# Optimization experiments

Measured on AMD Instinct MI355X. Metric: run time of the kernel, lower is better.

The kernel has to match this reference:

```python
import jax, jax.numpy as jnp
from jax import lax
import numpy as np

D_MODEL = 1024
BATCH = 8
SEQ = 2048
DEPTH = 4
DEC_BATCH = 128
DEC_SEQ = 8

D_MIX = D_MODEL
A_HEADS = 4
A_WIDTH = D_MIX // 4
A_HEAD_DIM = A_WIDTH // A_HEADS
CHUNK = 128
B_WIDTH = D_MIX // 4
CONV_B = 3
C_WIDTH = D_MIX // 2
SSM_HEAD_DIM = 64
SSM_HEADS = C_WIDTH // SSM_HEAD_DIM
SSM_GROUPS = 2
SSM_HPG = SSM_HEADS // SSM_GROUPS
D_STATE = 128
CONV_C = 4
SSD_CHUNK = 128
SSM_CONV_DIM = C_WIDTH + 2 * SSM_GROUPS * D_STATE
D_FF = 4 * D_MODEL
EPS = 1e-5
D_IN = 2 * A_WIDTH + 3 * B_WIDTH + C_WIDTH + SSM_CONV_DIM + SSM_HEADS


def rmsnorm(x, g):
    xf = x.astype(jnp.float32)
    y = xf * lax.rsqrt(jnp.mean(xf * xf, axis=-1, keepdims=True) + EPS)
    return (y * g.astype(jnp.float32)).astype(x.dtype)


def causal_dwconv(inp, prev, w, b=None):
    K = w.shape[0]
    T = inp.shape[1]
    full = jnp.concatenate([prev.astype(inp.dtype), inp], axis=1)
    out = full[:, 0:T] * w[0]
    for k in range(1, K):
        out = out + full[:, k:k + T] * w[k]
    if b is not None:
        out = out + b
    return out, full[:, T:]


def chunk_mlp(u, v, w_s, b_s):
    bsz, T, _ = u.shape
    n_c = -(-T // CHUNK)
    pad = n_c * CHUNK - T
    vp = jnp.pad(v, ((0, 0), (0, pad), (0, 0))).reshape(bsz, n_c, CHUNK, A_HEADS, A_HEAD_DIM)
    mask = jnp.tril(jnp.ones((CHUNK, CHUNK), dtype=bool))
    wm = jnp.where(mask[None], w_s, jnp.zeros((), w_s.dtype))
    s = jnp.einsum('hts,bcshe->bcthe', wm, vp) + jnp.transpose(b_s)[None, None, :, :, None]
    s = s.reshape(bsz, n_c * CHUNK, A_WIDTH)[:, :T]
    return u * s


def ssd(x, dt, A, Bm, Cm, h0):
    bsz, T = x.shape[0], x.shape[1]
    L = min(SSD_CHUNK, T)
    n_c = -(-T // L)
    pad = n_c * L - T
    padt = lambda a: jnp.pad(a, [(0, 0), (0, pad)] + [(0, 0)] * (a.ndim - 2))
    xs = padt(x).reshape(bsz, n_c, L, SSM_GROUPS, SSM_HPG, SSM_HEAD_DIM)
    dts = padt(dt).reshape(bsz, n_c, L, SSM_GROUPS, SSM_HPG)
    Bs = padt(Bm).reshape(bsz, n_c, L, SSM_GROUPS, D_STATE)
    Cs = padt(Cm).reshape(bsz, n_c, L, SSM_GROUPS, D_STATE)
    a = dts * A.reshape(SSM_GROUPS, SSM_HPG)
    cum = jnp.cumsum(a, axis=2)
    tril = jnp.tril(jnp.ones((L, L), dtype=bool))[None, None, :, :, None, None]
    seg = cum[:, :, :, None] - cum[:, :, None, :]
    decay = jnp.exp(jnp.where(tril, seg, -jnp.inf))
    cb = jnp.einsum('bctgn,bcsgn->bctsg', Cs, Bs)
    wts = cb[..., None] * decay * dts[:, :, None]
    y_diag = jnp.einsum('bctsgk,bcsgkp->bctgkp', wts, xs)
    decay_end = jnp.exp(cum[:, :, -1:] - cum)
    states = jnp.einsum('bcsgn,bcsgk,bcsgkp->bcgkpn', Bs, decay_end * dts, xs)
    chunk_decay = jnp.exp(cum[:, :, -1])

    def step(h, inp):
        st, dec = inp
        return dec[..., None, None] * h + st, h

    h_init = h0.reshape(bsz, SSM_GROUPS, SSM_HPG, SSM_HEAD_DIM, D_STATE)
    h_final, h_starts = lax.scan(step, h_init,
                                 (jnp.moveaxis(states, 1, 0), jnp.moveaxis(chunk_decay, 1, 0)))
    h_starts = jnp.moveaxis(h_starts, 0, 1)
    y_off = jnp.einsum('bctgn,bcgkpn->bctgkp', Cs, h_starts) * jnp.exp(cum)[..., None]
    y = (y_diag + y_off).reshape(bsz, n_c * L, SSM_HEADS, SSM_HEAD_DIM)[:, :T]
    return y, h_final.reshape(bsz, SSM_HEADS, SSM_HEAD_DIM, D_STATE)


def layer(x, conv_prev, sconv_prev, ssm_prev, g1, w_in, w_s, b_s, conv_w, sconv_w, sconv_b,
          dt_bias, a_log, d_skip, ssm_norm, w_out, g2, w_ff1, w_ff2):
    bsz, T, _ = x.shape
    h = rmsnorm(x, g1)
    proj = h @ w_in
    cuts = np.cumsum([A_WIDTH, A_WIDTH, B_WIDTH, B_WIDTH, B_WIDTH, C_WIDTH, SSM_CONV_DIM])
    u, v, bgate, cgate, hb, z, xbc, dt_raw = jnp.split(proj, cuts, axis=-1)

    u = jax.nn.gelu(u, approximate=False)
    v = jax.nn.gelu(v, approximate=False)
    ya = chunk_mlp(u, v, w_s, b_s)
    v_rows = v[:, ((T - 1) // CHUNK) * CHUNK:]

    conv_out, conv_new = causal_dwconv(cgate * hb, conv_prev, conv_w)
    yb = bgate * conv_out

    xbc_c, sconv_new = causal_dwconv(xbc, sconv_prev, sconv_w, sconv_b)
    xbc_c = jax.nn.silu(xbc_c)
    xs, Bm, Cm = jnp.split(xbc_c, [C_WIDTH, C_WIDTH + SSM_GROUPS * D_STATE], axis=-1)
    xs = xs.reshape(bsz, T, SSM_HEADS, SSM_HEAD_DIM).astype(jnp.float32)
    Bm = Bm.reshape(bsz, T, SSM_GROUPS, D_STATE).astype(jnp.float32)
    Cm = Cm.reshape(bsz, T, SSM_GROUPS, D_STATE).astype(jnp.float32)
    dt = jax.nn.softplus(dt_raw.astype(jnp.float32) + dt_bias.astype(jnp.float32))
    A = -jnp.exp(a_log.astype(jnp.float32))
    y, ssm_new = ssd(xs, dt, A, Bm, Cm, ssm_prev.astype(jnp.float32))
    y = y + d_skip.astype(jnp.float32)[:, None] * xs
    y = y.reshape(bsz, T, C_WIDTH).astype(x.dtype)
    yc = rmsnorm(y * jax.nn.silu(z), ssm_norm)

    x = x + jnp.concatenate([ya, yb, yc], axis=-1) @ w_out
    f = jnp.square(jax.nn.relu(rmsnorm(x, g2) @ w_ff1))
    x = x + f @ w_ff2
    return x, v_rows, conv_new, sconv_new, ssm_new.astype(x.dtype)


def trunk(x, conv0, sconv0, ssm0, norm1, w_in, w_s, b_s, conv_w, ssm_conv_w, ssm_conv_b,
          dt_bias, a_log, d_skip, ssm_norm, w_out, norm2, w_ff1, w_ff2, final_norm):
    vs, cs, scs, ss = [], [], [], []
    for l in range(DEPTH):
        x, v_rows, c_new, sc_new, s_new = layer(
            x, conv0[l], sconv0[l], ssm0[l], norm1[l], w_in[l], w_s[l], b_s[l], conv_w[l],
            ssm_conv_w[l], ssm_conv_b[l], dt_bias[l], a_log[l], d_skip[l], ssm_norm[l],
            w_out[l], norm2[l], w_ff1[l], w_ff2[l])
        vs.append(v_rows); cs.append(c_new); scs.append(sc_new); ss.append(s_new)
    y = rmsnorm(x, final_norm)
    return y, jnp.stack(vs), jnp.stack(cs), jnp.stack(scs), jnp.stack(ss)


def setup_inputs(seed: int = 0) -> dict:
    key = jax.random.key(seed)
    ks = jax.random.split(key, 24)
    nrm = lambda k, shape, s: jax.random.normal(k, shape, jnp.float32) * s
    dt0 = jnp.exp(jax.random.uniform(ks[10], (DEPTH, SSM_HEADS), jnp.float32)
                  * (np.log(0.1) - np.log(0.001)) + np.log(0.001))
    return {
        "x_prompt": nrm(ks[0], (BATCH, SEQ, D_MODEL), 1.0),
        "x_sample": nrm(ks[1], (DEC_BATCH, DEC_SEQ, D_MODEL), 1.0),
        "state_conv": nrm(ks[2], (DEPTH, DEC_BATCH, CONV_B - 1, B_WIDTH), 0.5),
        "state_ssm_conv": nrm(ks[3], (DEPTH, DEC_BATCH, CONV_C - 1, SSM_CONV_DIM), 1.0),
        "state_ssm": nrm(ks[4], (DEPTH, DEC_BATCH, SSM_HEADS, SSM_HEAD_DIM, D_STATE), 0.1),
        "norm1": 1.0 + nrm(ks[5], (DEPTH, D_MODEL), 0.02),
        "w_in": nrm(ks[6], (DEPTH, D_MODEL, D_IN), D_MODEL ** -0.5),
        "w_s": nrm(ks[7], (DEPTH, A_HEADS, CHUNK, CHUNK), CHUNK ** -0.5),
        "b_s": nrm(ks[8], (DEPTH, A_HEADS, CHUNK), 0.1),
        "conv_w": nrm(ks[9], (DEPTH, CONV_B, B_WIDTH), CONV_B ** -0.5),
        "ssm_conv_w": nrm(ks[11], (DEPTH, CONV_C, SSM_CONV_DIM), CONV_C ** -0.5),
        "ssm_conv_b": nrm(ks[12], (DEPTH, SSM_CONV_DIM), 0.02),
        "dt_bias": dt0 + jnp.log(-jnp.expm1(-dt0)),
        "a_log": jnp.log(jax.random.uniform(ks[13], (DEPTH, SSM_HEADS), jnp.float32, 1.0, 16.0)),
        "d_skip": 1.0 + nrm(ks[14], (DEPTH, SSM_HEADS), 0.02),
        "ssm_norm": 1.0 + nrm(ks[15], (DEPTH, C_WIDTH), 0.02),
        "w_out": nrm(ks[16], (DEPTH, D_MIX, D_MODEL), D_MIX ** -0.5),
        "norm2": 1.0 + nrm(ks[17], (DEPTH, D_MODEL), 0.02),
        "w_ff1": nrm(ks[18], (DEPTH, D_MODEL, D_FF), D_MODEL ** -0.5),
        "w_ff2": nrm(ks[19], (DEPTH, D_FF, D_MODEL), D_FF ** -0.5),
        "final_norm": 1.0 + nrm(ks[20], (D_MODEL,), 0.02),
    }


def reference(x_prompt, x_sample, state_conv, state_ssm_conv, state_ssm, norm1, w_in, w_s, b_s,
              conv_w, ssm_conv_w, ssm_conv_b, dt_bias, a_log, d_skip, ssm_norm, w_out, norm2,
              w_ff1, w_ff2, final_norm):
    bp = x_prompt.shape[0]
    dtp = x_prompt.dtype
    conv0 = jnp.zeros((DEPTH, bp, CONV_B - 1, B_WIDTH), dtp)
    sconv0 = jnp.zeros((DEPTH, bp, CONV_C - 1, SSM_CONV_DIM), dtp)
    ssm0 = jnp.zeros((DEPTH, bp, SSM_HEADS, SSM_HEAD_DIM, D_STATE), dtp)
    y_prompt, chunk_v_prompt, conv_prompt, ssm_conv_prompt, ssm_prompt = trunk(
        x_prompt, conv0, sconv0, ssm0, norm1, w_in, w_s, b_s, conv_w, ssm_conv_w, ssm_conv_b,
        dt_bias, a_log, d_skip, ssm_norm, w_out, norm2, w_ff1, w_ff2, final_norm)
    y_sample, chunk_v_sample, conv_sample, ssm_conv_sample, ssm_sample = trunk(
        x_sample, state_conv, state_ssm_conv, state_ssm, norm1, w_in, w_s, b_s, conv_w,
        ssm_conv_w, ssm_conv_b, dt_bias, a_log, d_skip, ssm_norm, w_out, norm2, w_ff1, w_ff2,
        final_norm)
    return (y_prompt, y_sample, chunk_v_prompt, conv_prompt, ssm_conv_prompt, ssm_prompt,
            chunk_v_sample, conv_sample, ssm_conv_sample, ssm_sample)
```

## Files before the change

kernel.hip:

```cpp
#include <hip/hip_runtime.h>
#include <cstdio>
#include <cstdint>

#ifndef MK_ONE_LAUNCH
#define MK_ONE_LAUNCH 1
#endif


template <int K> __device__ __forceinline__ float xswz(float v) { return __builtin_bit_cast(float, __builtin_amdgcn_ds_swizzle(__builtin_bit_cast(int, v), (K << 10) | 0x1f)); }
__device__ __forceinline__ float sum_halves(float v) {
    const unsigned b = __builtin_bit_cast(unsigned, v); unsigned b2 = b; asm volatile("" : "+v"(b2));
    auto r = __builtin_amdgcn_permlane32_swap(b, b2, false, false); unsigned r0 = r[0], r1 = r[1]; asm volatile("" : "+v"(r0), "+v"(r1));
    return __builtin_bit_cast(float, r0) + __builtin_bit_cast(float, r1);
}
__device__ __forceinline__ float softplus_f(float v) {
    const float e = __expf(-fabsf(v));
    const float lg = e < 0.03125f ? e * (1.0f - e * (0.5f - e * (0.33333334f - 0.25f * e))) : __logf(1.0f + e);
    return fmaxf(v, 0.f) + lg;
}

namespace pg8 {
#define PG8_LAS __attribute__((address_space(3)))
typedef unsigned short bf16_t;
typedef short bf16x8 __attribute__((ext_vector_type(8)));
// ... 481 lines not shown
__device__ __forceinline__ void small_gemm_phase(PG8_LAS unsigned char* lds, const bf16_t* A, const bf16_t* Bt, const int K, const int nN, const int n_units, const int first_unit, const int unit_stride, const EpiS& E, const int tid) {
    constexpr int NP = TS / 64, NM = TS == 128 ? 4 : 1, LPS = 2 * NP;
    const int wid = __builtin_amdgcn_readfirstlane(tid >> 6), lane = tid & 63, fr = lane & 15, fq = lane >> 4;
    const int wr = TS == 128 ? (wid >> 2) : 0, wc = TS == 128 ? (wid & 3) : (wid >> 2), mq = wid & 3;
    const int nt = K / BK;
    unsigned voffA[NP], voffB[NP];
#pragma unroll
    for (int i = 0; i < NP; ++i) { int R, C; stage_rc(tid * 16 + i * 8192, R, C); const int Rb = (R & ~31) + perm32(R & 31); voffA[i] = (unsigned)(R * K + C) * 2u; voffB[i] = (unsigned)(Rb * K + C) * 2u; }
    const unsigned ldsw = (unsigned)wid * 1024u;
    const int aoff = TS == 128 ? lds_byte(wr * 64 + fr, fq * 8) : lds_byte(mq * 16 + fr, fq * 8), boff = 16384 + lds_byte(wc * 32 + fr, fq * 8);
#define SM_STAGE(st, kt) do { _Pragma("unroll") for (int _i = 0; _i < NP; ++_i) { \
        __builtin_amdgcn_global_load_lds((const unsigned*)(cA + voffA[_i] + (size_t)(kt) * 128), (PG8_LAS unsigned*)(lds + (st) * SM_STAGE_BYTES + ldsw + _i * 8192), 16, 0, 0); \
        __builtin_amdgcn_global_load_lds((const unsigned*)(cB + voffB[_i] + (size_t)(kt) * 128), (PG8_LAS unsigned*)(lds + (st) * SM_STAGE_BYTES + 16384 + ldsw + _i * 8192), 16, 0, 0); } } while (0)
#define SM_WAIT_V(n) asm volatile("s_waitcnt vmcnt(%0)" :: "n"(n) : "memory")
    for (int u = first_unit; u < n_units; u += unit_stride) {
        const int pm = u / nN, pn = u % nN;
        const char* cA = (const char*)A + (size_t)pm * TS * K * 2; const char* cB = (const char*)Bt + (size_t)pn * TS * K * 2;
        f32x4 acc[NM][2];
#pragma unroll
        for (int m = 0; m < NM; ++m) { acc[m][0] = (f32x4){0.f, 0.f, 0.f, 0.f}; acc[m][1] = (f32x4){0.f, 0.f, 0.f, 0.f}; }
        E.begin(pm, pn, wr, mq, fr);
        asm volatile("s_waitcnt vmcnt(0)" ::: "memory"); __builtin_amdgcn_s_barrier();
        SM_STAGE(0, 0); SM_STAGE(1, 1); SM_STAGE(2, 2);
#pragma unroll 1
        for (int t = 0; t < nt; ++t) {
            if (t + 2 < nt) SM_WAIT_V(2 * LPS); else if (t + 1 < nt) SM_WAIT_V(LPS); else SM_WAIT_V(0);
            __builtin_amdgcn_s_barrier();
            if (t + 3 < nt) SM_STAGE((t + 3) & 3, t + 3);
            if (E.RESCALE) { if (t == 8) E.rescale(acc); }
            const PG8_LAS unsigned char* sb = lds + (t & 3) * SM_STAGE_BYTES;
            bf16x8 Af[NM][2], Bf[2][2];
#pragma unroll
            for (int m = 0; m < NM; ++m)
#pragma unroll
                for (int k = 0; k < 2; ++k) Af[m][k] = *(const PG8_LAS bf16x8*)(sb + aoff + m * 2048 + k * 1024);
#pragma unroll
            for (int n = 0; n < 2; ++n)
#pragma unroll
                for (int k = 0; k < 2; ++k) Bf[n][k] = *(const PG8_LAS bf16x8*)(sb + boff + n * 2048 + k * 1024);
#pragma unroll
            for (int m = 0; m < NM; ++m)
#pragma unroll
                for (int n = 0; n < 2; ++n)
#pragma unroll
                    for (int k = 0; k < 2; ++k) acc[m][n] = __builtin_amdgcn_mfma_f32_16x16x32_bf16(Bf[n][k], Af[m][k], acc[m][n], 0, 0, 0);
        }
        E.store(acc, pm, pn, wr, wc, mq, fr, fq, lds, tid);
    }
    asm volatile("s_waitcnt vmcnt(0)" ::: "memory"); __builtin_amdgcn_s_barrier();
#undef SM_STAGE
#undef SM_WAIT_V
}
struct SEpiFF1 {
    static constexpr bool RESCALE = false;
    bf16_t* O; int ldc; const float* ss; int row_base;
    __device__ __forceinline__ void begin(int, int, int, int, int) const {}
    __device__ __forceinline__ void rescale(f32x4 (&)[4][2]) const {}
    __device__ __forceinline__ void store(const f32x4 (&acc)[4][2], int pm, int pn, int wr, int wc, int, int fr, int fq, PG8_LAS unsigned char*, int) const {
        const size_t r0 = (size_t)row_base + (size_t)pm * 128; bf16_t* Ot = O + (r0 * ldc + (size_t)pn * 128); const float* sst = ss + r0 * 16;
        unsigned rl0 = (unsigned)(wr * 64 + fr), cl0 = (unsigned)(wc * 32 + 8 * fq); asm volatile("" : "+v"(rl0), "+v"(cl0));
        unsigned vo[4]; f32x4 sv[4];
#pragma unroll
        for (int m = 0; m < 4; ++m) vo[m] = ((rl0 + (unsigned)(m * 16)) * 16u + 4u * (unsigned)fq) * 4u;
        ld4_b128(sv, sst, vo);
#pragma unroll
        for (int m = 0; m < 4; ++m) { const unsigned rl = rl0 + (unsigned)(m * 16); const float rs = rstd_from_slots(sv[m]);
            f32x4 v0 = acc[m][0] * rs, v1 = acc[m][1] * rs;
            v0 = __builtin_elementwise_max(v0, (f32x4){0.f, 0.f, 0.f, 0.f}); v1 = __builtin_elementwise_max(v1, (f32x4){0.f, 0.f, 0.f, 0.f}); v0 = v0 * v0; v1 = v1 * v1;
            u32x4 w; w.x = cvt_pk_bf16(v0[0], v0[1]); w.y = cvt_pk_bf16(v0[2], v0[3]); w.z = cvt_pk_bf16(v1[0], v1[1]); w.w = cvt_pk_bf16(v1[2], v1[3]);
            *(u32x4*)(Ot + (rl * (unsigned)ldc + cl0)) = w; }
    }
};
struct SEpiDt {
    static constexpr bool RESCALE = false;
    float* DT; const float* ss; const float* bias; const float* ssx;
    __device__ __forceinline__ void begin(int, int, int, int, int) const {}
    __device__ __forceinline__ void rescale(f32x4 (&)[1][2]) const {}
    __device__ __forceinline__ void store(const f32x4 (&acc)[1][2], int pm, int, int, int wc, int mq, int fr, int fq, PG8_LAS unsigned char*, int) const {
        const size_t r0 = (size_t)pm * 64; unsigned rl = (unsigned)(mq * 16 + fr); asm volatile("" : "+v"(rl));
        float rs;
        if (pm < 256) { f32x4 sv; ld1_b128(sv, ss + r0 * 16, (rl * 16u + 4u * (unsigned)fq) * 4u); rs = rstd_from_slots(sv); }
        else { f32x4 s0, s1; ld2_b128(s0, s1, ssx + (r0 - 16384) * 32, (rl * 32u + 8u * (unsigned)fq) * 4u); rs = rstd_from_slots32(s0, s1); }
        if (wc == 0 && fq == 0) { const f32x4 b0 = *(const f32x4*)bias, b1 = *(const f32x4*)(bias + 4); f32x4 d0, d1;
#pragma unroll
            for (int i = 0; i < 4; ++i) { d0[i] = softplus_f(acc[0][0][i] * rs + b0[i]); d1[i] = softplus_f(acc[0][1][i] * rs + b1[i]); }
            float* dst = DT + (r0 + rl) * 8; *(f32x4*)dst = d0; *(f32x4*)(dst + 4) = d1; }
    }
};
template <bool RS> struct SEpiRes {
    static constexpr bool RESCALE = RS;
    const float* base; float* X; bf16_t* XB; float* ssout; const float* ssg; int row_base;
    mutable float rsl;
    __device__ __forceinline__ void begin(int pm, int, int, int mq, int fr) const {
        if (RS) { f32x2 v; ld1_b64(v, ssg + ((size_t)row_base + (size_t)pm * 64) * 2, (unsigned)(mq * 16 + fr) * 8u); rsl = __builtin_amdgcn_rsqf((v.x + v.y) * (1.0f / 512.0f) + 1e-5f); }
    }
    __device__ __forceinline__ void rescale(f32x4 (&acc)[1][2]) const { acc[0][0] = acc[0][0] * rsl; acc[0][1] = acc[0][1] * rsl; }
    __device__ __forceinline__ void store(const f32x4 (&acc)[1][2], int pm, int pn, int, int wc, int mq, int fr, int fq, PG8_LAS unsigned char* lds, int tid) const {
        const size_t r0 = (size_t)row_base + (size_t)pm * 64, tb = r0 * 1024 + (size_t)pn * 64;
        const float* bt = base + tb; float* Xt = X + tb; bf16_t* XBt = XB + tb;
        unsigned rl = (unsigned)(mq * 16 + fr), cl0 = (unsigned)(wc * 32 + 8 * fq); asm volatile("" : "+v"(rl), "+v"(cl0));
// ... 491 lines not shown
        if ((t & 1) == nh) Yo[(size_t)t * 512] = y;
    }
    const float e7 = sm[16 + 7];
#pragma unroll
    for (int i = 0; i < 16; ++i) H[i] = H[i] * e7;
#pragma unroll
    for (int s2 = 0; s2 < 8; ++s2) { const float cx = sm[24 + s2] * Xs[s2 * 64 + p];
#pragma unroll
        for (int i = 0; i < 16; ++i) H[i] += *(const LAS f32x4*)(Bs + s2 * 128 + 64 * nh + 4 * i) * cx; }
    float* ho = F.out + O_SS + ((size_t)(l * NDB + s) * 8 + h) * 8192 + p * 128 + 64 * nh;
#pragma unroll
    for (int i = 0; i < 16; ++i) *(f32x4*)(ho + 4 * i) = H[i];
}

__device__ __forceinline__ void m2_combined(const Frame& F, int l, int us, int u0) {
    const int tid = F.tid, gq = tid >> 7, tl = tid & 127, p = tl >> 1, nh = tl & 1, u = u0 + gq, s = u >> 3, h = u & 7, g = h >> 2, r0 = s * DSEQ;
    LAS float* base = (LAS float*)F.lds + gq * 2688;
    LAS float* Xs = base;
    LAS float* Bs = Xs + 512;
    LAS float* Cs = Bs + 1024;
    LAS float* cbs = Cs + 1024;
    LAS float* sm = cbs + 64;
    const float* XBCS = (const float*)(F.ws + WS_XBCS); const float* DT = (const float*)(F.ws + WS_DT);
    const float* h0 = F.inp(I_SSM) + ((size_t)(l * NDB + s) * 8 + h) * 8192 + p * 128 + 64 * nh;
    __syncthreads();
    f32x4 H[16];
#pragma unroll
    for (int i = 0; i < 16; ++i) H[i] = *(const f32x4*)(h0 + 4 * i);
    f32x4 xv_, bv_[2], cv_[2]; float dv_[8];
    xv_ = *(const f32x4*)(XBCS + (size_t)(r0 + (tl >> 4)) * 1024 + h * 64 + 4 * (tl & 15));
#pragma unroll
    for (int j = 0; j < 2; ++j) { const int i = tl + 128 * j, t = i >> 5, q = i & 31;
        bv_[j] = *(const f32x4*)(XBCS + (size_t)(r0 + t) * 1024 + 512 + g * 128 + 4 * q); cv_[j] = *(const f32x4*)(XBCS + (size_t)(r0 + t) * 1024 + 768 + g * 128 + 4 * q); }
#pragma unroll
    for (int t2 = 0; t2 < 8; ++t2) dv_[t2] = DT[(size_t)(MP + r0 + t2) * 8 + h];
    const int bh_ = us >> 2, ps_ = 16 * (us & 3) + (tid >> 5), ns_ = 4 * (tid & 31);
    const bf16* SB_ = (const bf16*)(F.ws + WS_SBUF) + ((size_t)bh_ * 16 * 64 + ps_) * 128 + ns_; const float* CD_ = (const float*)(F.ws + WS_CD) + bh_ * 16;
    bf16* HB_ = (bf16*)(F.ws + WS_HB) + ((size_t)bh_ * 16 * 64 + ps_) * 128 + ns_;
    v2u S_[16]; float cd_[16];
#pragma unroll
    for (int c = 0; c < 16; ++c) { S_[c] = *(const v2u*)(SB_ + (size_t)c * 8192); cd_[c] = CD_[c]; }
    const float A = -expf(F.inp(I_ALOG)[l * 8 + h]);
    asm volatile("" ::: "memory");
    {
        f32x4 Hs = (f32x4){0.f, 0.f, 0.f, 0.f};
#pragma unroll
        for (int c = 0; c < 16; ++c) {
            if (c > 0) { v2u o; o.x = pg8::cvt_pk_bf16(Hs.x, Hs.y); o.y = pg8::cvt_pk_bf16(Hs.z, Hs.w); *(v2u*)(HB_ + (size_t)c * 8192) = o; }
            Hs = Hs * cd_[c] + (f32x4){bflo(S_[c].x), bfhi(S_[c].x), bflo(S_[c].y), bfhi(S_[c].y)};
        }
        *(f32x4*)(F.out + O_SP + ((size_t)l * 64 + bh_) * 8192 + ps_ * 128 + ns_) = Hs;
    }
    *(LAS f32x4*)(Xs + 4 * tl) = xv_;
#pragma unroll
    for (int j = 0; j < 2; ++j) { const int i = tl + 128 * j; *(LAS f32x4*)(Bs + 4 * i) = bv_[j]; *(LAS f32x4*)(Cs + 4 * i) = cv_[j]; }
    if (tl < 8) {
        float cs = 0.f, c7 = 0.f, d = 0.f;
#pragma unroll
        for (int t2 = 0; t2 < 8; ++t2) { const float dd = dv_[t2]; c7 += dd * A; if (t2 <= tl) cs += dd * A; if (t2 == tl) d = dd; }
        sm[tl] = d; sm[8 + tl] = cs; sm[16 + tl] = __expf(cs); sm[24 + tl] = __expf(c7 - cs) * d;
    }
    __syncthreads();
    {
        const int t = p >> 3, s2 = p & 7; float a = 0.f;
#pragma unroll
        for (int i = 0; i < 16; ++i) { const f32x4 cv = *(const LAS f32x4*)(Cs + t * 128 + 64 * nh + 4 * i), bv = *(const LAS f32x4*)(Bs + s2 * 128 + 64 * nh + 4 * i); a += (cv.x * bv.x + cv.y * bv.y) + (cv.z * bv.z + cv.w * bv.w); }
        a += xswz<1>(a);
        if (nh == 0) cbs[p] = s2 <= t ? a * __expf(sm[8 + t] - sm[8 + s2]) * sm[s2] : 0.f;
    }
    __syncthreads();
    const float dsk = F.inp(I_DSK)[l * 8 + h];
    float* Yo = (float*)(F.ws + WS_YS) + (size_t)r0 * 512 + h * 64 + p;
#pragma unroll
    for (int t = 0; t < 8; ++t) {
        float a = 0.f;
#pragma unroll
        for (int i = 0; i < 16; ++i) { const f32x4 cv = *(const LAS f32x4*)(Cs + t * 128 + 64 * nh + 4 * i); a += (H[i].x * cv.x + H[i].y * cv.y) + (H[i].z * cv.z + H[i].w * cv.w); }
        a += xswz<1>(a);
        float y = a * sm[16 + t] + dsk * Xs[t * 64 + p];
#pragma unroll
        for (int s2 = 0; s2 <= t; ++s2) y += cbs[t * 8 + s2] * Xs[s2 * 64 + p];
        if ((t & 1) == nh) Yo[(size_t)t * 512] = y;
    }
    const float e7 = sm[16 + 7];
#pragma unroll
    for (int i = 0; i < 16; ++i) H[i] = H[i] * e7;
#pragma unroll
    for (int s2 = 0; s2 < 8; ++s2) { const float cx = sm[24 + s2] * Xs[s2 * 64 + p];
#pragma unroll
        for (int i = 0; i < 16; ++i) H[i] += *(const LAS f32x4*)(Bs + s2 * 128 + 64 * nh + 4 * i) * cx; }
    float* ho = F.out + O_SS + ((size_t)(l * NDB + s) * 8 + h) * 8192 + p * 128 + 64 * nh;
#pragma unroll
    for (int i = 0; i < 16; ++i) *(f32x4*)(ho + 4 * i) = H[i];
}

typedef float f32x2_t __attribute__((ext_vector_type(2))); typedef __bf16 bf16x2_t __attribute__((ext_vector_type(2)));
__device__ __forceinline__ unsigned cvtpk_s(float lo, float hi) { const f32x2_t v = {lo, hi}; const bf16x2_t bb = __builtin_convertvector(v, bf16x2_t); return __builtin_bit_cast(unsigned, bb); }
__device__ __forceinline__ void m3_prompt_unit(const Frame& F, int l, int u) {
    const int g = u & 1, c = (u >> 1) & 15, b = u >> 5, r0 = b * SEQ + c * 128;
    int tid = F.tid, lane = F.lane, w = F.wave;
    LAS float* cumT = (LAS float*)F.lds;
    LAS float* dtT = cumT + 512;
    LAS float* sqp = dtT + 512;
    LAS bf16* Cm = (LAS bf16*)(F.lds + 8192);
    LAS bf16* Bm = Cm + 128 * LDT;
    LAS bf16* XT = Bm + 128 * LDT;
    const bf16* PROJ = (const bf16*)(F.ws + WS_PROJ); bf16* YCAT = (bf16*)(F.ws + WS_YCAT); const bf16* XBCB = (const bf16*)(F.ws + WS_XBCB);
    __syncthreads();
    { const int t = tid >> 2, hl = tid & 3; cumT[hl * 128 + t] = ((const float*)(F.ws + WS_CUM))[(size_t)(r0 + t) * 8 + 4 * g + hl]; dtT[hl * 128 + t] = ((const float*)(F.ws + WS_DT))[(size_t)(r0 + t) * 8 + 4 * g + hl]; }
    {
        v4u cbv[8];
#pragma unroll
        for (int j = 0; j < 8; ++j) { const int i = tid + 512 * j, which = i >> 11, row = (i >> 4) & 127, ck = i & 15; cbv[j] = *(const v4u*)(XBCB + (size_t)(r0 + row) * DM + (which ? 512 : 768) + 128 * g + 8 * ck); }
        const int po = tid & 31, t0 = 8 * (tid >> 5); v4u xr[8];
#pragma unroll
        for (int tt = 0; tt < 8; ++tt) xr[tt] = *(const v4u*)(XBCB + (size_t)(r0 + t0 + tt) * DM + 256 * g + 8 * po);
        asm volatile("" ::: "memory");
#pragma unroll
        for (int j = 0; j < 8; ++j) { const int i = tid + 512 * j, which = i >> 11, row = (i >> 4) & 127, ck = i & 15; *(LAS v4u*)((which ? Bm : Cm) + row * LDT + 8 * ck) = cbv[j]; }
#pragma unroll
        for (int j = 0; j < 8; ++j) { const unsigned sel = (j & 1) ? 0x07060302u : 0x05040100u; v4u o;
            o.x = __builtin_amdgcn_perm(xr[1][j >> 1], xr[0][j >> 1], sel); o.y = __builtin_amdgcn_perm(xr[3][j >> 1], xr[2][j >> 1], sel);
            o.z = __builtin_amdgcn_perm(xr[5][j >> 1], xr[4][j >> 1], sel); o.w = __builtin_amdgcn_perm(xr[7][j >> 1], xr[6][j >> 1], sel);
            *(LAS v4u*)(XT + (8 * po + j) * LDT + t0) = o; }
    }
    __syncthreads();
    M_RELAUNDER();
    const int hl = w & 3, th = w >> 2, h = 4 * g + hl, half = lane >> 5, l31 = lane & 31;
    const LAS float* cumh = cumT + hl * 128; const LAS float* dth = dtT + hl * 128;
    f32x16 y[2][2];
#pragma unroll
    for (int a = 0; a < 2; ++a)
#pragma unroll
        for (int q = 0; q < 2; ++q)
#pragma unroll
            for (int i = 0; i < 16; ++i) y[a][q][i] = 0.f;
    if (c > 0) {
        const bf16* hsrc = (const bf16*)(F.ws + WS_HB) + ((size_t)(b * 8 + h) * 16 + c) * 8192 + l31 * 128 + 8 * half;
#pragma unroll
        for (int k = 0; k < 128; k += 16) {
            const s16x8 hb0 = *(const s16x8*)(hsrc + k), hb1 = *(const s16x8*)(hsrc + 32 * 128 + k);
#pragma unroll
            for (int tbl = 0; tbl < 2; ++tbl) { const s16x8 ca = *(const LAS s16x8*)(Cm + (32 * (2 * th + tbl) + l31) * LDT + k + 8 * half);
                y[tbl][0] = __builtin_amdgcn_mfma_f32_32x32x16_bf16(ca, hb0, y[tbl][0], 0, 0, 0); y[tbl][1] = __builtin_amdgcn_mfma_f32_32x32x16_bf16(ca, hb1, y[tbl][1], 0, 0, 0); }
        }
#pragma unroll
        for (int tbl = 0; tbl < 2; ++tbl)
#pragma unroll
            for (int q4 = 0; q4 < 4; ++q4) { const f32x4 cv = *(const LAS f32x4*)(cumh + 32 * (2 * th + tbl) + 8 * q4 + 4 * half);
#pragma unroll
                for (int i = 0; i < 4; ++i) { const float e = __expf(cv[i]); y[tbl][0][4 * q4 + i] *= e; y[tbl][1][4 * q4 + i] *= e; } }
    }
#pragma unroll
    for (int tbl = 0; tbl < 2; ++tbl) {
        const int tb = 2 * th + tbl; const int t = 32 * tb + l31; const float ct = cumh[t];
#pragma unroll 1
        for (int sb = 0; sb <= tb; ++sb) {
            f32x16 x;
#pragma unroll
            for (int i = 0; i < 16; ++i) x[i] = 0.f;
            x = mma32(Bm + (32 * sb) * LDT, Cm + (32 * tb) * LDT, 128, x, lane);
#pragma unroll
            for (int q4 = 0; q4 < 4; ++q4) { const f32x4 cs = *(const LAS f32x4*)(cumh + 32 * sb + 8 * q4 + 4 * half), ds = *(const LAS f32x4*)(dth + 32 * sb + 8 * q4 + 4 * half);
#pragma unroll
// ... 21 lines not shown
            for (int reg = 0; reg < 16; ++reg) zr[q][reg] = PROJ[(size_t)(r0 + 32 * tb + crow(reg, half)) * DING + C_Z + h * 64 + 32 * q + l31];
#pragma unroll
        for (int q = 0; q < 2; ++q) { const int p = 32 * q + l31, col = h * 64 + p;
#pragma unroll
            for (int reg = 0; reg < 16; ++reg) { const int t = 32 * tb + crow(reg, half);
                const float xv = bf2f(XT[(hl * 64 + p) * LDT + t]); const float yv = y[tbl][q][reg] + dsk * xv;
                const float z = bf2f(zr[q][reg]); const float gv = yv * silu_f(z);
                sq[reg] += gv * gv; YCAT[(size_t)(r0 + t) * DM + YC_YC + col] = (bf16)f2bf(gv); } }
#pragma unroll
        for (int reg = 0; reg < 16; ++reg) { float v = sq[reg]; v += xswz<1>(v); v += xswz<2>(v); v += xswz<4>(v); v += xswz<8>(v); v += xswz<16>(v);
            if (l31 == 0) sqp[hl * 128 + 32 * tb + crow(reg, half)] = v; }
    }
    __syncthreads();
    if (tid < 128) ((float*)(F.ws + WS_SSG))[(size_t)(r0 + tid) * 2 + g] = (sqp[tid] + sqp[128 + tid]) + (sqp[256 + tid] + sqp[384 + tid]);
}

__device__ __forceinline__ void conv_sample_phase(const Frame& F, int l) {
    const int gw = F.vcu * NWAVES + F.wave, NGW = F.G * NWAVES, lane = F.lane;
    const bf16* PROJ = (const bf16*)(F.ws + WS_PROJ); bf16* YCAT = (bf16*)(F.ws + WS_YCAT); float* XBCS = (float*)(F.ws + WS_XBCS);
    const float* cw = F.inp(I_CW) + l * 3 * 256; const float* scw = F.inp(I_SCW) + l * 4 * 1024; const float* scb = F.inp(I_SCB) + l * 1024;
    const int wi_ = (F.vcu & 31) * NWAVES + F.wave;
    for (int r = F.G == 256 ? MP + 128 * (F.vcu >> 5) + wi_ : MP + gw; F.G == 256 ? (wi_ < 128 && r < MP + 128 * (F.vcu >> 5) + 128) : r < M; r += F.G == 256 ? 1024 : NGW) {
        const int t = (r - MP) & 7, sidx = (r - MP) >> 3;
        {
            const int ch = 4 * lane; v2u cgr[3], hbr[3]; f32x4 str[3], w3[3];
#pragma unroll
            for (int k = 0; k < 3; ++k) { const int back = 2 - k, rp = (t - back >= 0) ? r - back : r, si = (t - back >= 0) ? 0 : 2 + t - back;
                cgr[k] = *(const v2u*)(PROJ + (size_t)rp * DING + C_CG + ch); hbr[k] = *(const v2u*)(PROJ + (size_t)rp * DING + C_HB + ch);
                str[k] = *(const f32x4*)(F.inp(I_SC) + ((size_t)(l * NDB + sidx) * 2 + si) * 256 + ch); w3[k] = *(const f32x4*)(cw + k * 256 + ch); }
            const v2u bg = *(const v2u*)(PROJ + (size_t)r * DING + C_BG + ch);
            asm volatile("" ::: "memory");
            float cin[3][4];
#pragma unroll
            for (int k = 0; k < 3; ++k) { const bool own = t - (2 - k) >= 0;
                cin[k][0] = own ? bflo(cgr[k].x) * bflo(hbr[k].x) : str[k].x; cin[k][1] = own ? bfhi(cgr[k].x) * bfhi(hbr[k].x) : str[k].y;
                cin[k][2] = own ? bflo(cgr[k].y) * bflo(hbr[k].y) : str[k].z; cin[k][3] = own ? bfhi(cgr[k].y) * bfhi(hbr[k].y) : str[k].w; }
            const float bgf[4] = {bflo(bg.x), bfhi(bg.x), bflo(bg.y), bfhi(bg.y)}; float yb[4];
#pragma unroll
            for (int j = 0; j < 4; ++j) yb[j] = bgf[j] * (w3[0][j] * cin[0][j] + w3[1][j] * cin[1][j] + w3[2][j] * cin[2][j]);
            v2u wv; wv.x = pk2(yb[0], yb[1]); wv.y = pk2(yb[2], yb[3]); *(v2u*)(YCAT + (size_t)r * DM + YC_YB + ch) = wv;
            if (t >= DSEQ - 2) { float* dst = F.out + O_CS + ((size_t)(l * NDB + sidx) * 2 + (t - (DSEQ - 2))) * 256; *(f32x4*)(dst + ch) = (f32x4){cin[2][0], cin[2][1], cin[2][2], cin[2][3]}; }
        }
        {
            v2u xr[4][4]; f32x4 str[4][4], w4[4][4], bq[4];
#pragma unroll
            for (int jg = 0; jg < 4; ++jg) { const int ch = jg * 256 + 4 * lane; bq[jg] = *(const f32x4*)(scb + ch);
#pragma unroll
                for (int k = 0; k < 4; ++k) { const int back = 3 - k, rp = (t - back >= 0) ? r - back : r, si = (t - back >= 0) ? 0 : 3 + t - back;
                    xr[jg][k] = *(const v2u*)(PROJ + (size_t)rp * DING + C_XBC + ch); str[jg][k] = *(const f32x4*)(F.inp(I_SSC) + ((size_t)(l * NDB + sidx) * 3 + si) * 1024 + ch);
                    w4[jg][k] = *(const f32x4*)(scw + k * 1024 + ch); } }
            asm volatile("" ::: "memory");
#pragma unroll
            for (int jg = 0; jg < 4; ++jg) { const int ch = jg * 256 + 4 * lane; float xv[4][4];
#pragma unroll
                for (int k = 0; k < 4; ++k) { const bool own = t - (3 - k) >= 0;
                    xv[k][0] = own ? bflo(xr[jg][k].x) : str[jg][k].x; xv[k][1] = own ? bfhi(xr[jg][k].x) : str[jg][k].y; xv[k][2] = own ? bflo(xr[jg][k].y) : str[jg][k].z; xv[k][3] = own ? bfhi(xr[jg][k].y) : str[jg][k].w; }
                f32x4 o;
#pragma unroll
                for (int j = 0; j < 4; ++j) { const float v = bq[jg][j] + w4[jg][0][j] * xv[0][j] + w4[jg][1][j] * xv[1][j] + w4[jg][2][j] * xv[2][j] + w4[jg][3][j] * xv[3][j]; o[j] = silu_f(v); }
                *(f32x4*)(XBCS + (size_t)(r - MP) * 1024 + ch) = o;
                if (t >= DSEQ - 3) { float* dst = F.out + O_SCS + ((size_t)(l * NDB + sidx) * 3 + (t - (DSEQ - 3))) * 1024; *(f32x4*)(dst + ch) = (f32x4){xv[3][0], xv[3][1], xv[3][2], xv[3][3]}; } }
        }
    }
}
__device__ __forceinline__ void mixa_sample_phase(const Frame& F, int l) {
    LAS bf16* Vs = (LAS bf16*)F.lds;
    LAS float* Wsl = (LAS float*)(F.lds + 4096);
    LAS float* Bsl = Wsl + 256;
    const bf16* PROJ = (const bf16*)(F.ws + WS_PROJ); bf16* YCAT = (bf16*)(F.ws + WS_YCAT);
    const int tid = F.tid;
    for (int u = F.G == 256 ? ((F.vcu & 31) < 16 ? 16 * (F.vcu >> 5) + (F.vcu & 31) : NDB) : F.vcu; u < NDB; u += F.G) {
        const int r0 = MP + u * 8;
        __syncthreads();
        {
            v4u vv = (v4u){0u, 0u, 0u, 0u}; float wq = 0.f, bq = 0.f; unsigned ur[8];
            if (tid < 256) vv = *(const v4u*)(PROJ + (size_t)(r0 + (tid >> 5)) * DING + C_V + (tid & 31) * 8);
            else { const int i = tid - 256, hh = i >> 6, tt = (i >> 3) & 7, s2 = i & 7; wq = F.inp(I_WS)[((size_t)(l * 4 + hh) * 128 + tt) * 128 + s2]; }
            if (tid < 32) bq = F.inp(I_BS)[(l * 4 + (tid >> 3)) * 128 + (tid & 7)];
            const int col = tid & 255;
#pragma unroll
            for (int t = 0; t < 8; ++t) ur[t] = PROJ[(size_t)(r0 + t) * DING + C_U + col];
            asm volatile("" ::: "memory");
            if (tid < 256) *(LAS v4u*)(Vs + (tid >> 5) * 256 + (tid & 31) * 8) = vv; else Wsl[tid - 256] = wq;
            if (tid < 32) Bsl[tid] = bq;
            __syncthreads();
            if (tid < 256) { const int h = col >> 6; float vcol[8];
#pragma unroll
                for (int t = 0; t < 8; ++t) vcol[t] = bf2f(Vs[t * 256 + col]);
#pragma unroll
                for (int t = 0; t < 8; ++t) { float acc = Bsl[h * 8 + t];
#pragma unroll
                    for (int s2 = 0; s2 <= t; ++s2) acc += Wsl[(h * 8 + t) * 8 + s2] * vcol[s2];
                    YCAT[(size_t)(r0 + t) * DM + YC_YA + col] = (bf16)f2bf(bf2f(ur[t]) * acc); } }
        }
// ... 83 lines not shown
                constexpr int I_IN_ = (DM / 64) * (DING / 32), I_ALL_ = DEPTH * ((DM / 64) * (DING / 32) + (DM / 64) * (DM / 32) + (DM / 64) * (FF / 32) + (FF / 64) * (DM / 32)), R_ = I_ALL_ - I_IN_;
                const int xx_ = (int)bar.x; int c0_ = 0, c1_ = 0, ct_ = 0;
#pragma unroll
                for (int j = 0; j < 8; ++j) { const int w_ = CVT_SHARE(j); if (j < xx_) c0_ += w_; if (j <= xx_) c1_ += w_; ct_ += w_; }
                const int blo_ = I_IN_ + (int)((long)R_ * c0_ / ct_), bhi_ = I_IN_ + (int)((long)R_ * c1_ / ct_);
                PH_TID(); p0_prologue(F, 4, blo_, bhi_);
            }
        }
        else if (ph == N_PHASES - 1) { PH_TID(); final_phase(F); }
        else {
            const int l = (ph - 1) / PH_PER_LAYER, s = (ph - 1) % PH_PER_LAYER;
#ifndef PROBE_S
#define PROBE_S -1
#endif
            for (int rep = 0; rep < ((s == PROBE_S) ? 2 : 1); ++rep) {
            bf16* XB = (bf16*)(F.ws + WS_XB); float* SS1 = (float*)(F.ws + WS_SS1); float* SS2 = (float*)(F.ws + WS_SS2); float* SSX1 = (float*)(F.ws + WS_SSX1); float* SSX2 = (float*)(F.ws + WS_SSX2);
            if (s == 0) {
                PH_TID();
                { pg8::GemmX g{XB, XB + (size_t)MP * DM, (const bf16*)(F.ws + WS_WIN) + (size_t)l * DING * DM, DM}; pg8::StaticOrder S; S.init(MP, DING, F.G, F.bid);
                  pg8::EpiScaleActX<0> E{(bf16*)(F.ws + WS_PROJ), (bf16*)(F.ws + WS_PROJ) + (size_t)MP * DING, DING, SS1, SSX1, 2};
                  pg8::gemm_phase_x<pg8::EpiScaleActX<0>, pg8::StaticOrder>(F.lds, g, S, E, F.tid); }
                PH_TID();
                { pg8::SEpiDt Ed{(float*)(F.ws + WS_DT), SS1, F.inp(I_DTB) + l * 8, (const float*)(F.ws + WS_SSX1)};
                  pg8::small_gemm_phase<64, pg8::SEpiDt>(F.lds, XB, (const bf16*)(F.ws + WS_WDTB) + (size_t)l * 64 * DM, DM, 1, MP / 64, F.vcu, F.G, Ed, F.tid);
                  if (F.G == 256) { if ((F.vcu & 31) < 2) { PH_TID(); const int us_ = MP / 64 + 2 * (F.vcu >> 5) + (F.vcu & 31);
                      pg8::small_gemm_phase<64, pg8::SEpiDt>(F.lds, XB, (const bf16*)(F.ws + WS_WDTB) + (size_t)l * 64 * DM, DM, 1, us_ + 1, us_, 1, Ed, F.tid); } }
                  else { PH_TID(); pg8::small_gemm_phase<64, pg8::SEpiDt>(F.lds, XB, (const bf16*)(F.ws + WS_WDTB) + (size_t)l * 64 * DM, DM, 1, M / 64, MP / 64 + F.vcu, F.G, Ed, F.tid); } }
            } else if (s == 1) {
                PH_TID();
                for (int u = F.vcu; u < 256; u += F.G) m1_prompt_unit(F, l, u);
                PH_TID(); conv_sample_phase(F, l); PH_TID(); mixa_sample_phase(F, l);
            } else if (s == 2) {
                PH_TID();
                if (F.G == 256) m2_combined(F, l, F.vcu, 4 * F.vcu);
                else { for (int u = F.vcu; u < 256; u += F.G) m2_scan_unit(F, l, u);
                    PH_TID();
                    for (int u = 4 * F.vcu; u < NDB * 8; u += 4 * F.G) ssd_sample_quad(F, l, u); }
            } else if (s == 3) {
                PH_TID();
                for (int u = F.vcu; u < 256; u += F.G) m3_prompt_unit(F, l, u);
                PH_TID(); gnorm_sample_phase(F, l);
            } else if (s == 4) {
                PH_TID();
                { pg8::GemmX g{(const bf16*)(F.ws + WS_YCAT), (const bf16*)(F.ws + WS_YCAT) + (size_t)MP * DM, (const bf16*)(F.ws + WS_WOUT) + (size_t)l * DM * DM, DM}; pg8::StaticOrder S; S.init(MP, DM, F.G, F.bid);
                  pg8::EpiResX<true> E{XB, SS2, SSX2, (const float*)(F.ws + WS_SSG)};
                  pg8::gemm_phase_x<pg8::EpiResX<true>, pg8::StaticOrder>(F.lds, g, S, E, F.tid); }
            } else if (s == 5) {
                PH_TID();
// ... 41 lines not shown
```

Baseline: 2.224 ms.

## Use MFMA for sample SSD, prefetch epilogue and state loads, rebalance unit mapping

The sample-path SSD step now stages the recurrent state, B and C in LDS as bf16 and computes the C·B scores and the C·H outputs with 16x16x32 bf16 MFMAs, replacing per-lane fp32 dot products and swizzle reductions. The state layout per thread changes to strided rows. The small dt GEMM epilogue now loads its row-scale slots and bias before the k-loop, so that latency is hidden. The chunk-state bf16 loads and the conv input rows are hoisted ahead of the syncs, and the unit-to-CU assignment of the dt GEMM and the mixer-A sample phase is reshuffled. In exchange, the bf16 rounding of state and C/B costs accuracy, and register pressure rises.

Result: faster. 2.128 ms (median of 2 runs) (-4.3%).

```diff
diff --git a/kernel.hip b/kernel.hip
--- a/kernel.hip
+++ b/kernel.hip
@@ -527,6 +527,8 @@
         E.begin(pm, pn, wr, mq, fr);
         asm volatile("s_waitcnt vmcnt(0)" ::: "memory"); __builtin_amdgcn_s_barrier();
         SM_STAGE(0, 0); SM_STAGE(1, 1); SM_STAGE(2, 2);
+        f32x4 pre0 = (f32x4){0.f, 0.f, 0.f, 0.f}, pre1 = pre0, pre2 = pre0, pre3 = pre0;
+        if constexpr (TS == 64) E.pre(pre0, pre1, pre2, pre3, pm, mq, fr, fq);
 #pragma unroll 1
         for (int t = 0; t < nt; ++t) {
             if (t + 2 < nt) SM_WAIT_V(2 * LPS); else if (t + 1 < nt) SM_WAIT_V(LPS); else SM_WAIT_V(0);
@@ -550,7 +552,7 @@
 #pragma unroll
                     for (int k = 0; k < 2; ++k) acc[m][n] = __builtin_amdgcn_mfma_f32_16x16x32_bf16(Bf[n][k], Af[m][k], acc[m][n], 0, 0, 0);
         }
-        E.store(acc, pm, pn, wr, wc, mq, fr, fq, lds, tid);
+        if constexpr (TS == 64) E.store_pre(acc, pre0, pre1, pre2, pre3, pm, wc, mq, fr, fq); else E.store(acc, pm, pn, wr, wc, mq, fr, fq, lds, tid);
     }
     asm volatile("s_waitcnt vmcnt(0)" ::: "memory"); __builtin_amdgcn_s_barrier();
 #undef SM_STAGE
@@ -581,6 +583,20 @@
     float* DT; const float* ss; const float* bias; const float* ssx;
     __device__ __forceinline__ void begin(int, int, int, int, int) const {}
     __device__ __forceinline__ void rescale(f32x4 (&)[1][2]) const {}
+    __device__ __forceinline__ void pre(f32x4& s0, f32x4& s1, f32x4& b0, f32x4& b1, int pm, int mq, int fr, int fq) const {
+        b0 = *(const f32x4*)bias; b1 = *(const f32x4*)(bias + 4);
+        const size_t r0 = (size_t)pm * 64; const unsigned rl = (unsigned)(mq * 16 + fr);
+        if (pm < 256) s0 = *(const f32x4*)(ss + (r0 + rl) * 16 + 4 * fq);
+        else { const float* q = ssx + (r0 - 16384 + rl) * 32 + 8 * fq; s0 = *(const f32x4*)q; s1 = *(const f32x4*)(q + 4); }
+    }
+    __device__ __forceinline__ void store_pre(const f32x4 (&acc)[1][2], const f32x4& s0, const f32x4& s1, const f32x4& b0, const f32x4& b1, int pm, int wc, int mq, int fr, int fq) const {
+        const size_t r0 = (size_t)pm * 64; const unsigned rl = (unsigned)(mq * 16 + fr);
+        const float rs = pm < 256 ? rstd_from_slots(s0) : rstd_from_slots32(s0, s1);
+        if (wc == 0 && fq == 0) { f32x4 d0, d1;
+#pragma unroll
+            for (int i = 0; i < 4; ++i) { d0[i] = softplus_f(acc[0][0][i] * rs + b0[i]); d1[i] = softplus_f(acc[0][1][i] * rs + b1[i]); }
+            float* dst = DT + (r0 + rl) * 8; *(f32x4*)dst = d0; *(f32x4*)(dst + 4) = d1; }
+    }
     __device__ __forceinline__ void store(const f32x4 (&acc)[1][2], int pm, int, int, int wc, int mq, int fr, int fq, PG8_LAS unsigned char*, int) const {
         const size_t r0 = (size_t)pm * 64; unsigned rl = (unsigned)(mq * 16 + fr); asm volatile("" : "+v"(rl));
         float rs;
@@ -1118,11 +1134,15 @@
     LAS float* cbs = Cs + 1024;
     LAS float* sm = cbs + 64;
     const float* XBCS = (const float*)(F.ws + WS_XBCS); const float* DT = (const float*)(F.ws + WS_DT);
-    const float* h0 = F.inp(I_SSM) + ((size_t)(l * NDB + s) * 8 + h) * 8192 + p * 128 + 64 * nh;
+    const float* h0 = F.inp(I_SSM) + ((size_t)(l * NDB + s) * 8 + h) * 8192 + 4 * tl;
+    LAS bf16* Hb = (LAS bf16*)(F.lds + 4 * 2688 * 4) + gq * (64 * 136);
+    const int hr = tl >> 5, hc = 4 * (tl & 31);
+    LAS bf16* Ct = (LAS bf16*)(F.lds + 4 * 2688 * 4 + 4 * 64 * 136 * 2) + gq * (16 * 136);
+    LAS bf16* Bt = Ct + 4 * (16 * 136);
     __syncthreads();
     f32x4 H[16];
 #pragma unroll
-    for (int i = 0; i < 16; ++i) H[i] = *(const f32x4*)(h0 + 4 * i);
+    for (int j = 0; j < 16; ++j) H[j] = *(const f32x4*)(h0 + 512 * j);
     f32x4 xv_, bv_[2], cv_[2]; float dv_[8];
     xv_ = *(const f32x4*)(XBCS + (size_t)(r0 + (tl >> 4)) * 1024 + h * 64 + 4 * (tl & 15));
 #pragma unroll
@@ -1147,9 +1167,14 @@
         }
         *(f32x4*)(F.out + O_SP + ((size_t)l * 64 + bh_) * 8192 + ps_ * 128 + ns_) = Hs;
     }
+#pragma unroll
+    for (int j = 0; j < 16; ++j) { v2u o; o.x = pg8::cvt_pk_bf16(H[j].x, H[j].y); o.y = pg8::cvt_pk_bf16(H[j].z, H[j].w); *(LAS v2u*)(Hb + (4 * j + hr) * 136 + hc) = o; }
     *(LAS f32x4*)(Xs + 4 * tl) = xv_;
 #pragma unroll
-    for (int j = 0; j < 2; ++j) { const int i = tl + 128 * j; *(LAS f32x4*)(Bs + 4 * i) = bv_[j]; *(LAS f32x4*)(Cs + 4 * i) = cv_[j]; }
+    for (int j = 0; j < 2; ++j) { const int i = tl + 128 * j; *(LAS f32x4*)(Bs + 4 * i) = bv_[j]; *(LAS f32x4*)(Cs + 4 * i) = cv_[j];
+        v2u cw; cw.x = pg8::cvt_pk_bf16(cv_[j].x, cv_[j].y); cw.y = pg8::cvt_pk_bf16(cv_[j].z, cv_[j].w); *(LAS v2u*)(Ct + (i >> 5) * 136 + 4 * (i & 31)) = cw;
+        v2u bw; bw.x = pg8::cvt_pk_bf16(bv_[j].x, bv_[j].y); bw.y = pg8::cvt_pk_bf16(bv_[j].z, bv_[j].w); *(LAS v2u*)(Bt + (i >> 5) * 136 + 4 * (i & 31)) = bw; }
+    { unsigned z0_ = 0u; asm volatile("" : "+v"(z0_)); *(LAS v4u*)(Ct + (8 + (tl >> 4)) * 136 + 8 * (tl & 15)) = (v4u){z0_, z0_, z0_, z0_}; *(LAS v4u*)(Bt + (8 + (tl >> 4)) * 136 + 8 * (tl & 15)) = (v4u){z0_, z0_, z0_, z0_}; }
     if (tl < 8) {
         float cs = 0.f, c7 = 0.f, d = 0.f;
 #pragma unroll
@@ -1157,37 +1182,43 @@
         sm[tl] = d; sm[8 + tl] = cs; sm[16 + tl] = __expf(cs); sm[24 + tl] = __expf(c7 - cs) * d;
     }
     __syncthreads();
+    if (tl < 64) {
+        const int fr_ = tl & 15, kq_ = tl >> 4; f32x4 d4 = (f32x4){0.f, 0.f, 0.f, 0.f};
+#pragma unroll
+        for (int ks = 0; ks < 4; ++ks) { const s16x8 av = *(const LAS s16x8*)(Ct + fr_ * 136 + 32 * ks + 8 * kq_), bv2 = *(const LAS s16x8*)(Bt + fr_ * 136 + 32 * ks + 8 * kq_);
+            d4 = __builtin_amdgcn_mfma_f32_16x16x32_bf16(av, bv2, d4, 0, 0, 0); }
+        if (kq_ < 2 && fr_ < 8) {
+#pragma unroll
+            for (int i = 0; i < 4; ++i) { const int t = 4 * kq_ + i, s2 = fr_; cbs[t * 8 + s2] = s2 <= t ? d4[i] * __expf(sm[8 + t] - sm[8 + s2]) * sm[s2] : 0.f; } }
+    }
+    __syncthreads();
+    const float dsk = F.inp(I_DSK)[l * 8 + h];
     {
-        const int t = p >> 3, s2 = p & 7; float a = 0.f;
-#pragma unroll
-        for (int i = 0; i < 16; ++i) { const f32x4 cv = *(const LAS f32x4*)(Cs + t * 128 + 64 * nh + 4 * i), bv = *(const LAS f32x4*)(Bs + s2 * 128 + 64 * nh + 4 * i); a += (cv.x * bv.x + cv.y * bv.y) + (cv.z * bv.z + cv.w * bv.w); }
-        a += xswz<1>(a);
-        if (nh == 0) cbs[p] = s2 <= t ? a * __expf(sm[8 + t] - sm[8 + s2]) * sm[s2] : 0.f;
-    }
-    __syncthreads();
-    const float dsk = F.inp(I_DSK)[l * 8 + h];
-    float* Yo = (float*)(F.ws + WS_YS) + (size_t)r0 * 512 + h * 64 + p;
-#pragma unroll
-    for (int t = 0; t < 8; ++t) {
-        float a = 0.f;
-#pragma unroll
-        for (int i = 0; i < 16; ++i) { const f32x4 cv = *(const LAS f32x4*)(Cs + t * 128 + 64 * nh + 4 * i); a += (H[i].x * cv.x + H[i].y * cv.y) + (H[i].z * cv.z + H[i].w * cv.w); }
-        a += xswz<1>(a);
-        float y = a * sm[16 + t] + dsk * Xs[t * 64 + p];
-#pragma unroll
-        for (int s2 = 0; s2 <= t; ++s2) y += cbs[t * 8 + s2] * Xs[s2 * 64 + p];
-        if ((t & 1) == nh) Yo[(size_t)t * 512] = y;
+        const int wl = (tl >> 6) & 1, ln = tl & 63, fr_ = ln & 15, kq_ = ln >> 4;
+        float* Yb = (float*)(F.ws + WS_YS) + (size_t)r0 * 512 + h * 64;
+#pragma unroll
+        for (int bb = 0; bb < 2; ++bb) { const int blk = 2 * wl + bb, pp = 16 * blk + fr_;
+            f32x4 acc4 = (f32x4){0.f, 0.f, 0.f, 0.f};
+#pragma unroll
+            for (int ks = 0; ks < 4; ++ks) { const s16x8 av = *(const LAS s16x8*)(Ct + fr_ * 136 + 32 * ks + 8 * kq_), bv2 = *(const LAS s16x8*)(Hb + pp * 136 + 32 * ks + 8 * kq_);
+                acc4 = __builtin_amdgcn_mfma_f32_16x16x32_bf16(av, bv2, acc4, 0, 0, 0); }
+            if (kq_ < 2) {
+#pragma unroll
+                for (int i = 0; i < 4; ++i) { const int t = 4 * kq_ + i; float y = acc4[i] * sm[16 + t] + dsk * Xs[t * 64 + pp];
+#pragma unroll
+                    for (int s2 = 0; s2 < 8; ++s2) y += cbs[t * 8 + s2] * Xs[s2 * 64 + pp];
+                    Yb[(size_t)t * 512 + pp] = y; } } }
     }
     const float e7 = sm[16 + 7];
 #pragma unroll
-    for (int i = 0; i < 16; ++i) H[i] = H[i] * e7;
-#pragma unroll
-    for (int s2 = 0; s2 < 8; ++s2) { const float cx = sm[24 + s2] * Xs[s2 * 64 + p];
-#pragma unroll
-        for (int i = 0; i < 16; ++i) H[i] += *(const LAS f32x4*)(Bs + s2 * 128 + 64 * nh + 4 * i) * cx; }
-    float* ho = F.out + O_SS + ((size_t)(l * NDB + s) * 8 + h) * 8192 + p * 128 + 64 * nh;
-#pragma unroll
-    for (int i = 0; i < 16; ++i) *(f32x4*)(ho + 4 * i) = H[i];
+    for (int j = 0; j < 16; ++j) H[j] = H[j] * e7;
+#pragma unroll
+    for (int s2 = 0; s2 < 8; ++s2) { const f32x4 bq = *(const LAS f32x4*)(Bs + s2 * 128 + hc); const float dq = sm[24 + s2];
+#pragma unroll
+        for (int j = 0; j < 16; ++j) H[j] += bq * (dq * Xs[s2 * 64 + 4 * j + hr]); }
+    float* ho = F.out + O_SS + ((size_t)(l * NDB + s) * 8 + h) * 8192 + 4 * tl;
+#pragma unroll
+    for (int j = 0; j < 16; ++j) *(f32x4*)(ho + 512 * j) = H[j];
 }
 
 typedef float f32x2_t __attribute__((ext_vector_type(2))); typedef __bf16 bf16x2_t __attribute__((ext_vector_type(2)));
@@ -1202,6 +1233,12 @@
     LAS bf16* Bm = Cm + 128 * LDT;
     LAS bf16* XT = Bm + 128 * LDT;
     const bf16* PROJ = (const bf16*)(F.ws + WS_PROJ); bf16* YCAT = (bf16*)(F.ws + WS_YCAT); const bf16* XBCB = (const bf16*)(F.ws + WS_XBCB);
+    s16x8 hbv[2][8];
+    { const int hl0 = w & 3, half0 = lane >> 5, l310 = lane & 31;
+      const bf16* hsrc0 = (const bf16*)(F.ws + WS_HB) + ((size_t)(b * 8 + 4 * g + hl0) * 16 + c) * 8192 + l310 * 128 + 8 * half0;
+      if (c > 0) {
+#pragma unroll
+          for (int kk = 0; kk < 8; ++kk) { hbv[0][kk] = *(const s16x8*)(hsrc0 + 16 * kk); hbv[1][kk] = *(const s16x8*)(hsrc0 + 32 * 128 + 16 * kk); } } }
     __syncthreads();
     { const int t = tid >> 2, hl = tid & 3; cumT[hl * 128 + t] = ((const float*)(F.ws + WS_CUM))[(size_t)(r0 + t) * 8 + 4 * g + hl]; dtT[hl * 128 + t] = ((const float*)(F.ws + WS_DT))[(size_t)(r0 + t) * 8 + 4 * g + hl]; }
     {
@@ -1232,10 +1269,9 @@
 #pragma unroll
             for (int i = 0; i < 16; ++i) y[a][q][i] = 0.f;
     if (c > 0) {
-        const bf16* hsrc = (const bf16*)(F.ws + WS_HB) + ((size_t)(b * 8 + h) * 16 + c) * 8192 + l31 * 128 + 8 * half;
 #pragma unroll
         for (int k = 0; k < 128; k += 16) {
-            const s16x8 hb0 = *(const s16x8*)(hsrc + k), hb1 = *(const s16x8*)(hsrc + 32 * 128 + k);
+            const s16x8 hb0 = hbv[0][k >> 4], hb1 = hbv[1][k >> 4];
 #pragma unroll
             for (int tbl = 0; tbl < 2; ++tbl) { const s16x8 ca = *(const LAS s16x8*)(Cm + (32 * (2 * th + tbl) + l31) * LDT + k + 8 * half);
                 y[tbl][0] = __builtin_amdgcn_mfma_f32_32x32x16_bf16(ca, hb0, y[tbl][0], 0, 0, 0); y[tbl][1] = __builtin_amdgcn_mfma_f32_32x32x16_bf16(ca, hb1, y[tbl][1], 0, 0, 0); }
@@ -1303,6 +1339,11 @@
     const int wi_ = (F.vcu & 31) * NWAVES + F.wave;
     for (int r = F.G == 256 ? MP + 128 * (F.vcu >> 5) + wi_ : MP + gw; F.G == 256 ? (wi_ < 128 && r < MP + 128 * (F.vcu >> 5) + 128) : r < M; r += F.G == 256 ? 1024 : NGW) {
         const int t = (r - MP) & 7, sidx = (r - MP) >> 3;
+        v2u xr[4][4];
+#pragma unroll
+        for (int jg = 0; jg < 4; ++jg)
+#pragma unroll
+            for (int k = 0; k < 4; ++k) { const int back = 3 - k, rp = (t - back >= 0) ? r - back : r; xr[jg][k] = *(const v2u*)(PROJ + (size_t)rp * DING + C_XBC + jg * 256 + 4 * lane); }
         {
             const int ch = 4 * lane; v2u cgr[3], hbr[3]; f32x4 str[3], w3[3];
 #pragma unroll
@@ -1323,12 +1364,12 @@
             if (t >= DSEQ - 2) { float* dst = F.out + O_CS + ((size_t)(l * NDB + sidx) * 2 + (t - (DSEQ - 2))) * 256; *(f32x4*)(dst + ch) = (f32x4){cin[2][0], cin[2][1], cin[2][2], cin[2][3]}; }
         }
         {
-            v2u xr[4][4]; f32x4 str[4][4], w4[4][4], bq[4];
+            f32x4 str[4][4], w4[4][4], bq[4];
 #pragma unroll
             for (int jg = 0; jg < 4; ++jg) { const int ch = jg * 256 + 4 * lane; bq[jg] = *(const f32x4*)(scb + ch);
 #pragma unroll
                 for (int k = 0; k < 4; ++k) { const int back = 3 - k, rp = (t - back >= 0) ? r - back : r, si = (t - back >= 0) ? 0 : 3 + t - back;
-                    xr[jg][k] = *(const v2u*)(PROJ + (size_t)rp * DING + C_XBC + ch); str[jg][k] = *(const f32x4*)(F.inp(I_SSC) + ((size_t)(l * NDB + sidx) * 3 + si) * 1024 + ch);
+                    str[jg][k] = *(const f32x4*)(F.inp(I_SSC) + ((size_t)(l * NDB + sidx) * 3 + si) * 1024 + ch);
                     w4[jg][k] = *(const f32x4*)(scw + k * 1024 + ch); } }
             asm volatile("" ::: "memory");
 #pragma unroll
@@ -1350,7 +1391,7 @@
     LAS float* Bsl = Wsl + 256;
     const bf16* PROJ = (const bf16*)(F.ws + WS_PROJ); bf16* YCAT = (bf16*)(F.ws + WS_YCAT);
     const int tid = F.tid;
-    for (int u = F.G == 256 ? ((F.vcu & 31) < 16 ? 16 * (F.vcu >> 5) + (F.vcu & 31) : NDB) : F.vcu; u < NDB; u += F.G) {
+    for (int u = F.G == 256 ? ((F.vcu & 31) >= 16 ? 16 * (F.vcu >> 5) + (F.vcu & 31) - 16 : NDB) : F.vcu; u < NDB; u += F.G) {
         const int r0 = MP + u * 8;
         __syncthreads();
         {
@@ -1480,8 +1521,9 @@
                   pg8::gemm_phase_x<pg8::EpiScaleActX<0>, pg8::StaticOrder>(F.lds, g, S, E, F.tid); }
                 PH_TID();
                 { pg8::SEpiDt Ed{(float*)(F.ws + WS_DT), SS1, F.inp(I_DTB) + l * 8, (const float*)(F.ws + WS_SSX1)};
-                  pg8::small_gemm_phase<64, pg8::SEpiDt>(F.lds, XB, (const bf16*)(F.ws + WS_WDTB) + (size_t)l * 64 * DM, DM, 1, MP / 64, F.vcu, F.G, Ed, F.tid);
-                  if (F.G == 256) { if ((F.vcu & 31) < 2) { PH_TID(); const int us_ = MP / 64 + 2 * (F.vcu >> 5) + (F.vcu & 31);
+                  { const int rk_ = F.vcu & 31, x0_ = 32 * (F.vcu >> 5);
+                    pg8::small_gemm_phase<64, pg8::SEpiDt>(F.lds, XB, (const bf16*)(F.ws + WS_WDTB) + (size_t)l * 64 * DM, DM, 1, F.G == 256 ? (rk_ >= 24 ? x0_ + 32 : 0) : MP / 64, F.G == 256 ? x0_ + rk_ - 24 : F.vcu, F.G == 256 ? 8 : F.G, Ed, F.tid); }
+                  if (F.G == 256) { if ((F.vcu & 31) >= 30) { PH_TID(); const int us_ = MP / 64 + 2 * (F.vcu >> 5) + (F.vcu & 31) - 30;
                       pg8::small_gemm_phase<64, pg8::SEpiDt>(F.lds, XB, (const bf16*)(F.ws + WS_WDTB) + (size_t)l * 64 * DM, DM, 1, us_ + 1, us_, 1, Ed, F.tid); } }
                   else { PH_TID(); pg8::small_gemm_phase<64, pg8::SEpiDt>(F.lds, XB, (const bf16*)(F.ws + WS_WDTB) + (size_t)l * 64 * DM, DM, 1, M / 64, MP / 64 + F.vcu, F.G, Ed, F.tid); } }
             } else if (s == 1) {
```
